# Performance work log

Hardware: AMD Instinct MI355X
Metric: run time of the kernel (lower is better)

The kernel has to match this reference:

```python
"""Bidirectional hybrid encoder trunk: DEPTH post-norm (DeepNorm) layers.

Each layer:
  z = x @ w_in  (single combined input projection, columns partitioned into
      [attention q | k | v | RG-LRU input | RG-LRU gelu gate | merge gate attn | merge gate rnn])
  branch A: banded-block sliding-window GQA (|i-j| <= 128) with partial rotary
            (first quarter of head dims, theta 5e5) and a learned per-head sink logit
  branch B: bidirectional RG-LRU (Griffin recurrent block): per-direction short
            width-4 depthwise conv (causal forward / anti-causal backward) and
            per-direction RG-LRU, directions summed, times gelu gate branch
  merge   : m = sigmoid(g_a) * (A @ w_proj_attn) + sigmoid(g_r) * (B @ w_proj_rnn)
  x <- LN(alpha * x + m @ w_out)
  channel mixer: GeGLU MLP with centred width-3 depthwise conv on the gate branch
  per-layer embedding: sigmoid(x @ w_ple_gate) * (p[i] @ w_ple)
  x <- LN(alpha * x + ffn(x) + ple)

Inputs: x (BATCH, SEQ, D_MODEL), p (DEPTH, BATCH, SEQ, 256), weights stacked over DEPTH.
Output: (BATCH, SEQ, D_MODEL).
"""
import jax, jax.numpy as jnp
from jax import lax
import numpy as np

D_MODEL = 1024
BATCH = 8
SEQ = 2048
DEPTH = 4

N_HEADS = 8
N_KV_HEADS = 2
HEAD_DIM = 128
Q_GROUP = N_HEADS // N_KV_HEADS
WINDOW = 128
BLOCK = 128
ROPE_THETA = 500000.0
ROPE_DIM = HEAD_DIM // 4
D_RNN = D_MODEL
N_RNN_BLOCKS = 4
RNN_BLOCK_W = D_RNN // N_RNN_BLOCKS
RNN_CONV_W = 4
RG_C = 8.0
D_FF = 3 * D_MODEL
FFN_CONV_W = 3
D_PLE = 256
LN_EPS = 1e-5
DN_ALPHA = (2 * DEPTH) ** 0.25
DN_BETA = (8 * DEPTH) ** -0.25

Q_WIDTH = N_HEADS * HEAD_DIM
KV_WIDTH = N_KV_HEADS * HEAD_DIM
IN_SIZES = (Q_WIDTH, KV_WIDTH, KV_WIDTH, D_RNN, D_RNN, D_MODEL, D_MODEL)
D_IN = sum(IN_SIZES)


def layer_norm(x, g, b):
    xf = x.astype(jnp.float32)
    mu = jnp.mean(xf, axis=-1, keepdims=True)
    var = jnp.mean(jnp.square(xf - mu), axis=-1, keepdims=True)
    y = (xf - mu) * lax.rsqrt(var + LN_EPS) * g.astype(jnp.float32) + b.astype(jnp.float32)
    return y.astype(x.dtype)


def rope_tables(seq_len, dtype):
    pos = jnp.arange(seq_len, dtype=jnp.float32)
    inv = ROPE_THETA ** (-jnp.arange(0, ROPE_DIM, 2, dtype=jnp.float32) / ROPE_DIM)
    ang = pos[:, None] * inv[None, :]
    return jnp.cos(ang).astype(dtype), jnp.sin(ang).astype(dtype)


def partial_rope(x, cos, sin):
    half = ROPE_DIM // 2
    x1, x2, rest = x[..., :half], x[..., half:ROPE_DIM], x[..., ROPE_DIM:]
    c = cos[None, :, None, :]
    s = sin[None, :, None, :]
    return jnp.concatenate([x1 * c - x2 * s, x2 * c + x1 * s, rest], axis=-1)


def band_blocks(t):
    bsz, s = t.shape[:2]
    nb = s // BLOCK
    tp = jnp.pad(t, ((0, 0), (BLOCK, BLOCK), (0, 0), (0, 0)))
    tb = tp.reshape(bsz, nb + 2, BLOCK, *t.shape[2:])
    return jnp.concatenate([tb[:, :-2], tb[:, 1:-1], tb[:, 2:]], axis=2)


def local_attention(q, k, v, sink):
    bsz, s = q.shape[:2]
    nb = s // BLOCK
    qb = q.reshape(bsz, nb, BLOCK, N_KV_HEADS, Q_GROUP, HEAD_DIM)
    kb = band_blocks(k)
    vb = band_blocks(v)
    logits = jnp.einsum('bnqhgd,bnkhd->bnhgqk', qb, kb,
                        preferred_element_type=jnp.float32) * (HEAD_DIM ** -0.5)
    qi = jnp.arange(BLOCK)[:, None]
    kj = jnp.arange(3 * BLOCK)[None, :]
    band = jnp.abs(kj - BLOCK - qi) <= WINDOW
    kpos = jnp.arange(nb)[:, None] * BLOCK - BLOCK + jnp.arange(3 * BLOCK)[None, :]
    in_range = (kpos >= 0) & (kpos < s)
    valid = band[None] & in_range[:, None, :]
    logits = jnp.where(valid[None, :, None, None], logits, -1e30)
    sink_col = jnp.broadcast_to(
        sink.astype(jnp.float32).reshape(1, 1, N_KV_HEADS, Q_GROUP, 1, 1),
        logits.shape[:-1] + (1,))
    probs = jax.nn.softmax(jnp.concatenate([logits, sink_col], axis=-1), axis=-1)[..., :-1]
    out = jnp.einsum('bnhgqk,bnkhd->bnqhgd', probs.astype(v.dtype), vb)
    return out.reshape(bsz, s, Q_WIDTH)


def directional_conv(x, w, b, reverse):
    kw = w.shape[0]
    s = x.shape[1]
    if reverse:
        xp = jnp.pad(x, ((0, 0), (0, kw - 1), (0, 0)))
        y = sum(w[k] * xp[:, k:k + s] for k in range(kw))
    else:
        xp = jnp.pad(x, ((0, 0), (kw - 1, 0), (0, 0)))
        y = sum(w[k] * xp[:, kw - 1 - k:kw - 1 - k + s] for k in range(kw))
    return y + b


def centred_conv(x, w, b):
    kw = w.shape[0]
    s = x.shape[1]
    pad = (kw - 1) // 2
    xp = jnp.pad(x, ((0, 0), (pad, pad), (0, 0)))
    return sum(w[k] * xp[:, k:k + s] for k in range(kw)) + b


def rg_lru(x, w_a, b_a, w_x, b_x, lam, reverse):
    bsz, s, c = x.shape
    xb = x.reshape(bsz, s, N_RNN_BLOCKS, RNN_BLOCK_W)
    gate_a = jax.nn.sigmoid(jnp.einsum('bsnc,ncd->bsnd', xb, w_a).reshape(bsz, s, c) + b_a)
    gate_x = jax.nn.sigmoid(jnp.einsum('bsnc,ncd->bsnd', xb, w_x).reshape(bsz, s, c) + b_x)
    log_a = -RG_C * gate_a.astype(jnp.float32) * jax.nn.softplus(-lam.astype(jnp.float32))
    a = jnp.exp(log_a)
    mult = jnp.sqrt(-jnp.expm1(2.0 * log_a))
    start = jnp.arange(s) == (s - 1 if reverse else 0)
    mult = jnp.where(start[None, :, None], 1.0, mult)
    u = x.astype(jnp.float32) * gate_x.astype(jnp.float32) * mult

    def combine(left, right):
        a_l, b_l = left
        a_r, b_r = right
        return a_l * a_r, a_r * b_l + b_r

    _, h = lax.associative_scan(combine, (a, u), reverse=reverse, axis=1)
    return h.astype(x.dtype)


def setup_inputs(seed: int = 0) -> dict:
    key = jax.random.key(seed)
    ks = jax.random.split(key, 32)
    f32 = jnp.float32
    L = DEPTH

    def nrm(k, shape, scale):
        return jax.random.normal(k, shape, f32) * scale

    rad = jax.random.uniform(ks[10], (L, 2, D_RNN), f32, 0.9, 0.999)
    return {
        "x": jax.random.normal(ks[0], (BATCH, SEQ, D_MODEL), f32),
        "p": jax.random.normal(ks[1], (DEPTH, BATCH, SEQ, D_PLE), f32),
        "ln_in_g": 1.0 + nrm(ks[2], (D_MODEL,), 0.02),
        "ln_in_b": nrm(ks[3], (D_MODEL,), 0.02),
        "w_in": nrm(ks[4], (L, D_MODEL, D_IN), D_MODEL ** -0.5),
        "attn_sink": nrm(ks[5], (L, N_HEADS), 0.5),
        "rnn_conv_w": nrm(ks[6], (L, 2, RNN_CONV_W, D_RNN), RNN_CONV_W ** -0.5),
        "rnn_conv_b": nrm(ks[7], (L, 2, D_RNN), 0.02),
        "rg_w_a": nrm(ks[8], (L, 2, N_RNN_BLOCKS, RNN_BLOCK_W, RNN_BLOCK_W), RNN_BLOCK_W ** -0.5),
        "rg_b_a": nrm(ks[9], (L, 2, D_RNN), 0.02),
        "rg_w_x": nrm(ks[11], (L, 2, N_RNN_BLOCKS, RNN_BLOCK_W, RNN_BLOCK_W), RNN_BLOCK_W ** -0.5),
        "rg_b_x": nrm(ks[12], (L, 2, D_RNN), 0.02),
        "rg_lambda": jnp.log(rad) - jnp.log1p(-rad),
        "w_proj_attn": nrm(ks[13], (L, Q_WIDTH, D_MODEL), Q_WIDTH ** -0.5),
        "w_proj_rnn": nrm(ks[14], (L, D_RNN, D_MODEL), D_RNN ** -0.5),
        "w_out": nrm(ks[15], (L, D_MODEL, D_MODEL), DN_BETA * D_MODEL ** -0.5),
        "ln1_g": 1.0 + nrm(ks[16], (L, D_MODEL), 0.02),
        "ln1_b": nrm(ks[17], (L, D_MODEL), 0.02),
        "w_up": nrm(ks[18], (L, D_MODEL, 2 * D_FF), D_MODEL ** -0.5),
        "ffn_conv_w": nrm(ks[19], (L, FFN_CONV_W, D_FF), FFN_CONV_W ** -0.5),
        "ffn_conv_b": nrm(ks[20], (L, D_FF), 0.02),
        "w_down": nrm(ks[21], (L, D_FF, D_MODEL), DN_BETA * D_FF ** -0.5),
        "w_ple": nrm(ks[22], (L, D_PLE, D_MODEL), DN_BETA * D_PLE ** -0.5),
        "w_ple_gate": nrm(ks[23], (L, D_MODEL, D_MODEL), D_MODEL ** -0.5),
        "ln2_g": 1.0 + nrm(ks[24], (L, D_MODEL), 0.02),
        "ln2_b": nrm(ks[25], (L, D_MODEL), 0.02),
    }


def reference(x, p, ln_in_g, ln_in_b, w_in, attn_sink, rnn_conv_w, rnn_conv_b,
              rg_w_a, rg_b_a, rg_w_x, rg_b_x, rg_lambda, w_proj_attn, w_proj_rnn,
              w_out, ln1_g, ln1_b, w_up, ffn_conv_w, ffn_conv_b, w_down,
              w_ple, w_ple_gate, ln2_g, ln2_b):
    bsz, s, _ = x.shape
    cos, sin = rope_tables(s, x.dtype)
    split_points = np.cumsum(IN_SIZES)[:-1].tolist()
    h = layer_norm(x, ln_in_g, ln_in_b)
    for i in range(DEPTH):
        z = h @ w_in[i]
        q, k, v, xr, yr, ga, gr = jnp.split(z, split_points, axis=-1)
        q = partial_rope(q.reshape(bsz, s, N_HEADS, HEAD_DIM), cos, sin)
        k = partial_rope(k.reshape(bsz, s, N_KV_HEADS, HEAD_DIM), cos, sin)
        v = v.reshape(bsz, s, N_KV_HEADS, HEAD_DIM)
        attn = local_attention(q, k, v, attn_sink[i])

        xf = directional_conv(xr, rnn_conv_w[i, 0], rnn_conv_b[i, 0], False)
        xb = directional_conv(xr, rnn_conv_w[i, 1], rnn_conv_b[i, 1], True)
        hr = (rg_lru(xf, rg_w_a[i, 0], rg_b_a[i, 0], rg_w_x[i, 0], rg_b_x[i, 0], rg_lambda[i, 0], False)
              + rg_lru(xb, rg_w_a[i, 1], rg_b_a[i, 1], rg_w_x[i, 1], rg_b_x[i, 1], rg_lambda[i, 1], True))
        rnn = hr * jax.nn.gelu(yr)

        merged = (jax.nn.sigmoid(ga) * (attn @ w_proj_attn[i])
                  + jax.nn.sigmoid(gr) * (rnn @ w_proj_rnn[i]))
        h = layer_norm(DN_ALPHA * h + merged @ w_out[i], ln1_g[i], ln1_b[i])

        gate, val = jnp.split(h @ w_up[i], 2, axis=-1)
        gate = centred_conv(gate, ffn_conv_w[i], ffn_conv_b[i])
        ffn = (jax.nn.gelu(gate) * val) @ w_down[i]
        ple = jax.nn.sigmoid(h @ w_ple_gate[i]) * (p[i] @ w_ple[i])
        h = layer_norm(DN_ALPHA * h + ffn + ple, ln2_g[i], ln2_b[i])
    return h
```

## Files before the change

### kernel.hip

```cpp
#include <hip/hip_runtime.h>
#include <hip/hip_cooperative_groups.h>
#include <cstdio>
#include <cstdint>
namespace cg = cooperative_groups;

#define LAS __attribute__((address_space(3)))
#define DI __device__ __forceinline__
typedef unsigned short bf16;
typedef short bf16x8 __attribute__((ext_vector_type(8)));
typedef float f32x4 __attribute__((ext_vector_type(4)));
typedef float f32x16 __attribute__((ext_vector_type(16)));
typedef unsigned u32x4 __attribute__((ext_vector_type(4)));
typedef unsigned u32x2 __attribute__((ext_vector_type(2)));
typedef __bf16 bf16x2_t __attribute__((ext_vector_type(2)));
typedef float f32x2_t __attribute__((ext_vector_type(2)));

constexpr int BATCH = 8, SEQ = 2048, D = 1024, DEPTH = 4, M = BATCH * SEQ;
constexpr int NH = 8, NKV = 2, HD = 128, DIN = 5632, DFF = 3072, DPLE = 256;
constexpr float LN_EPS = 1e-5f;
constexpr float DN_ALPHA = 1.6817928305074290f;
constexpr float LOG2E = 1.4426950408889634f;
constexpr float QSCALE = 0.08838834764831845f * LOG2E;

constexpr size_t MiB = 1u << 20;
// ... 148 lines not shown
#undef PG8_LDB
#undef PG8_MMA
#undef PG8_WAIT_V
#undef PG8_WAIT_L
#undef PG8_BAR
#undef PG8_SCHED
}
}
using pg8::Unit;
typedef f32x4 AccT[2][2][4][2];
#define EPI_ARGS const f32x4 (&acc)[2][2][4][2], const Unit& u, int wr, int wc, int fr, int fq
#define EPI_FOR_ROWS _Pragma("unroll") for (int ai = 0; ai < 2; ++ai) _Pragma("unroll") for (int m = 0; m < 4; ++m)
#define EPI_ROW (u.pm * 256 + ai * 128 + wr * 64 + m * 16 + fr)
#define EPI_V8(bj) { acc[ai][bj][m][0][0], acc[ai][bj][m][0][1], acc[ai][bj][m][0][2], acc[ai][bj][m][0][3], acc[ai][bj][m][1][0], acc[ai][bj][m][1][1], acc[ai][bj][m][1][2], acc[ai][bj][m][1][3] }

struct EpiIn {
    static constexpr bool AFTER_DRAIN = false;
    bf16* Z; const float* rope;
    DI void operator()(EPI_ARGS) const {
        const int pn = u.pn; size_t base; int ldc, colt, mode;
        if (pn < 4) { base = Z_Q; ldc = 1024; colt = pn * 256; mode = 0; }
        else if (pn == 4) { base = Z_K; ldc = 256; colt = 0; mode = 0; }
        else if (pn == 5) { base = Z_V; ldc = 256; colt = 0; mode = 1; }
        else { const int arr = (pn - 6) >> 2; base = (size_t)M * (1536 + 1024 * arr); ldc = 1024; colt = ((pn - 6) & 3) * 256; mode = arr == 0 ? 1 : (arr == 1 ? 2 : 3); }
        const float qs = pn < 4 ? QSCALE : 1.f;
        const bool rope_w = (mode == 0) && (wc == 0);
        EPI_FOR_ROWS {
            const int row = EPI_ROW;
            bf16* rowp = Z + base + (size_t)row * ldc + colt + wc * 32 + 8 * fq;
            f32x4 cs[4];
            if (rope_w) { const f32x4* rp = (const f32x4*)(rope + ((row & (SEQ - 1)) * 16 + 8 * (fq & 1)) * 2);
#pragma unroll
                for (int i = 0; i < 4; ++i) cs[i] = rp[i]; }
#pragma unroll
            for (int bj = 0; bj < 2; ++bj) {
                float v[8] = EPI_V8(bj);
                if (mode == 0) {
                    if (rope_w) {
#pragma unroll
                        for (int e = 0; e < 8; ++e) { const float pr = shx(v[e], 32, fq * 16 + fr); const float cc = cs[e >> 1][(e & 1) * 2], ss = cs[e >> 1][(e & 1) * 2 + 1];
                            v[e] = v[e] * cc + (fq < 2 ? -pr * ss : pr * ss); }
                    }
#pragma unroll
                    for (int e = 0; e < 8; ++e) v[e] *= qs;
                } else if (mode == 2) {
#pragma unroll
                    for (int e = 0; e < 8; ++e) v[e] = gelu_t(v[e]);
                } else if (mode == 3) {
#pragma unroll
                    for (int e = 0; e < 8; ++e) v[e] = sigm(v[e]);
                }
                *(u32x4*)(rowp + bj * 128) = pack8(v);
            }
        }
    }
};
struct EpiGate {
    static constexpr bool AFTER_DRAIN = false;
    const bf16* XFB; bf16* LA; bf16* U; const float* b_a; const float* b_x; const float* lam;
    DI void operator()(EPI_ARGS) const {
        const int dir = u.g >> 2, blk = u.g & 3;
        const int ch0 = blk * 256 + u.pn * 128 + wc * 32 + 8 * fq;
        float ba[8], bx[8], cl[8];
#pragma unroll
        for (int e = 0; e < 8; ++e) { ba[e] = b_a[dir * 1024 + ch0 + e]; bx[e] = b_x[dir * 1024 + ch0 + e];
            const float l = lam[dir * 1024 + ch0 + e]; cl[e] = -8.f * __builtin_amdgcn_logf(1.f + __builtin_amdgcn_exp2f(-LOG2E * l)); }
        EPI_FOR_ROWS {
            const int row = EPI_ROW; const int t = row & (SEQ - 1);
            const bool start = dir ? (t == SEQ - 1) : (t == 0);
            const size_t off = ((size_t)dir * M + row) * 1024 + ch0;
            float x[8]; unpack8(*(const u32x4*)(XFB + off), x);
            const float va[8] = EPI_V8(0); const float vx[8] = EPI_V8(1);
            float la[8], uu[8];
#pragma unroll
            for (int e = 0; e < 8; ++e) { const float ra = sigm(va[e] + ba[e]), gx = sigm(vx[e] + bx[e]); la[e] = ra * cl[e];
                const float mult = start ? 1.f : __builtin_amdgcn_sqrtf(fmaxf(1.f - __builtin_amdgcn_exp2f(2.f * la[e]), 0.f)); uu[e] = x[e] * gx * mult; }
            *(u32x4*)(LA + off) = pack8(la); *(u32x4*)(U + off) = pack8(uu);
            __builtin_amdgcn_sched_barrier(0);
        }
    }
};
enum { EP_PA = 0, EP_PR, EP_OUT, EP_PLE1, EP_PLE2, EP_DOWN, EP_UP };
template <int MODE> struct EpiX {
    static constexpr bool AFTER_DRAIN = false;
    float* F;
    float* TR;
    const bf16* S;
    bf16* O;
    DI void operator()(EPI_ARGS) const {
        EPI_FOR_ROWS {
            const int row = EPI_ROW;
#pragma unroll
            for (int bj = 0; bj < 2; ++bj) {
                const int col = u.pn * 256 + bj * 128 + wc * 32 + 8 * fq;
                float v[8] = EPI_V8(bj);
                if constexpr (MODE == EP_UP) { *(u32x4*)(O + (size_t)row * (2 * DFF) + col) = pack8(v); }
                else {
                    const size_t off = (size_t)row * 1024 + col;
                    if constexpr (MODE == EP_PA) { float s[8]; unpack8(*(const u32x4*)(S + off), s);
                        *(f32x4*)(F + off) = (f32x4){v[0] * s[0], v[1] * s[1], v[2] * s[2], v[3] * s[3]}; *(f32x4*)(F + off + 4) = (f32x4){v[4] * s[4], v[5] * s[5], v[6] * s[6], v[7] * s[7]}; }
                    if constexpr (MODE == EP_PR) { float s[8]; unpack8(*(const u32x4*)(S + off), s); const f32x4 t0 = *(const f32x4*)(F + off), t1 = *(const f32x4*)(F + off + 4);
                        float r[8] = {t0[0] + v[0] * s[0], t0[1] + v[1] * s[1], t0[2] + v[2] * s[2], t0[3] + v[3] * s[3], t1[0] + v[4] * s[4], t1[1] + v[5] * s[5], t1[2] + v[6] * s[6], t1[3] + v[7] * s[7]};
                        *(u32x4*)(O + off) = pack8(r); }
                    if constexpr (MODE == EP_OUT) { const f32x4 t0 = *(const f32x4*)(F + off), t1 = *(const f32x4*)(F + off + 4);
                        *(f32x4*)(F + off) = (f32x4){DN_ALPHA * t0[0] + v[0], DN_ALPHA * t0[1] + v[1], DN_ALPHA * t0[2] + v[2], DN_ALPHA * t0[3] + v[3]};
                        *(f32x4*)(F + off + 4) = (f32x4){DN_ALPHA * t1[0] + v[4], DN_ALPHA * t1[1] + v[5], DN_ALPHA * t1[2] + v[6], DN_ALPHA * t1[3] + v[7]}; }
                    if constexpr (MODE == EP_PLE1) { *(f32x4*)(F + off) = (f32x4){v[0], v[1], v[2], v[3]}; *(f32x4*)(F + off + 4) = (f32x4){v[4], v[5], v[6], v[7]}; }
                    if constexpr (MODE == EP_PLE2) { const f32x4 p0 = *(const f32x4*)(F + off), p1 = *(const f32x4*)(F + off + 4); const f32x4 t0 = *(const f32x4*)(TR + off), t1 = *(const f32x4*)(TR + off + 4);
                        *(f32x4*)(TR + off) = (f32x4){DN_ALPHA * t0[0] + sigm(v[0]) * p0[0], DN_ALPHA * t0[1] + sigm(v[1]) * p0[1], DN_ALPHA * t0[2] + sigm(v[2]) * p0[2], DN_ALPHA * t0[3] + sigm(v[3]) * p0[3]};
                        *(f32x4*)(TR + off + 4) = (f32x4){DN_ALPHA * t1[0] + sigm(v[4]) * p1[0], DN_ALPHA * t1[1] + sigm(v[5]) * p1[1], DN_ALPHA * t1[2] + sigm(v[6]) * p1[2], DN_ALPHA * t1[3] + sigm(v[7]) * p1[3]}; }
                    if constexpr (MODE == EP_DOWN) { const f32x4 t0 = *(const f32x4*)(F + off), t1 = *(const f32x4*)(F + off + 4);
                        *(f32x4*)(F + off) = (f32x4){t0[0] + v[0], t0[1] + v[1], t0[2] + v[2], t0[3] + v[3]}; *(f32x4*)(F + off + 4) = (f32x4){t1[0] + v[4], t1[1] + v[5], t1[2] + v[6], t1[3] + v[7]}; }
                }
            }
            if constexpr (MODE == EP_PLE2 || MODE == EP_PR) __builtin_amdgcn_sched_barrier(0);
            else if constexpr (MODE != EP_UP && MODE != EP_PLE1) { if (m & 1) __builtin_amdgcn_sched_barrier(0); }
        }
    }
};

struct EpiLn {
    static constexpr bool AFTER_DRAIN = true;
    float* trunk; bf16* HB; const float* g; const float* bt; unsigned long long* X; unsigned* cnt; float scale;
    DI void operator()(EPI_ARGS) const {}
    DI void fused(f32x4 (&acc)[2][2][4][2], const Unit& u, int wr, int wc, int fr, int fq, LAS unsigned char* lds, int tid) const {
        LAS f32x2_t* P = (LAS f32x2_t*)lds;
        LAS f32x2_t* Sst = (LAS f32x2_t*)(lds + 8192);
        const int lane = fq * 16 + fr;
        const int col0 = u.pn * 256 + wc * 32 + 8 * fq;
        EPI_FOR_ROWS {
            const int row = EPI_ROW; float s1 = 0.f, s2 = 0.f;
#pragma unroll
            for (int bj = 0; bj < 2; ++bj) { const float* tp = trunk + (size_t)row * 1024 + col0 + bj * 128;
#pragma unroll
                for (int n = 0; n < 2; ++n) { const f32x4 t = *(const f32x4*)(tp + 4 * n); f32x4 y = acc[ai][bj][m][n] + scale * t; acc[ai][bj][m][n] = y;
                    s1 += (y[0] + y[1]) + (y[2] + y[3]); s2 += (y[0] * y[0] + y[1] * y[1]) + (y[2] * y[2] + y[3] * y[3]); } }
            s1 += shx(s1, 16, lane); s2 += shx(s2, 16, lane); s1 += shx(s1, 32, lane); s2 += shx(s2, 32, lane);
            if (fq == 0) P[(ai * 128 + wr * 64 + m * 16 + fr) * 4 + wc] = (f32x2_t){s1, s2};
            if (m & 1) __builtin_amdgcn_sched_barrier(0);
        }
        LDS_WAIT(); __builtin_amdgcn_s_barrier(); asm volatile("" ::: "memory");
        unsigned long long* slot = X + ((size_t)u.pm * 256 + (tid & 255)) * 4;
        if (tid < 256) { const f32x2_t a = P[tid * 4 + 0], b = P[tid * 4 + 1], c2 = P[tid * 4 + 2], d = P[tid * 4 + 3];
            const float t1 = (a.x + b.x) + (c2.x + d.x), t2 = (a.y + b.y) + (c2.y + d.y);
            __hip_atomic_store(slot + u.pn, ((unsigned long long)__float_as_uint(t2) << 32) | __float_as_uint(t1), __ATOMIC_RELAXED, __HIP_MEMORY_SCOPE_AGENT); }
        asm volatile("s_waitcnt vmcnt(0)" ::: "memory"); __builtin_amdgcn_s_barrier(); asm volatile("" ::: "memory");
        if (tid == 0) {
            __hip_atomic_fetch_add(cnt + u.pm * 16, 1u, __ATOMIC_RELAXED, __HIP_MEMORY_SCOPE_AGENT);
            unsigned sp = 0; while (__hip_atomic_load(cnt + u.pm * 16, __ATOMIC_RELAXED, __HIP_MEMORY_SCOPE_AGENT) < 4u) { __builtin_amdgcn_s_sleep(1); if (++sp > (1u << 22)) break; }
            __builtin_amdgcn_fence(__ATOMIC_ACQUIRE, "agent"); asm volatile("s_waitcnt vmcnt(0)" ::: "memory");
        }
        __builtin_amdgcn_s_barrier(); asm volatile("" ::: "memory");
        if (tid < 256) { float t1 = 0.f, t2 = 0.f;
#pragma unroll
            for (int j = 0; j < 4; ++j) { const unsigned long long v = __hip_atomic_load(slot + j, __ATOMIC_RELAXED, __HIP_MEMORY_SCOPE_AGENT); t1 += __uint_as_float((unsigned)v); t2 += __uint_as_float((unsigned)(v >> 32)); }
            const float mean = t1 * (1.f / D), var = fmaxf(t2 * (1.f / D) - mean * mean, 0.f);
            Sst[tid] = (f32x2_t){mean, __builtin_amdgcn_rsqf(var + LN_EPS)}; }
        LDS_WAIT(); __builtin_amdgcn_s_barrier(); asm volatile("" ::: "memory");
        f32x4 gg[2][2], bb[2][2];
#pragma unroll
        for (int bj = 0; bj < 2; ++bj)
#pragma unroll
// ... 102 lines not shown
    const int k0 = 64 * kb, n0 = 32 * nb;
#pragma unroll 8
    for (int i = 0; i < 32; ++i) { const int kk = 2 * i + (lane >> 5); scr[kk * 33 + (lane & 31)] = W[(size_t)(k0 + kk) * N + n0 + (lane & 31)]; }
    LDS_WAIT(); asm volatile("" ::: "memory");
    const int c = lane & 7;
#pragma unroll
    for (int j = 0; j < 4; ++j) { const int n = (lane >> 3) + 8 * j; const LAS float* s = scr + (8 * c) * 33 + n;
        u32x4 o; o.x = pk2(s[0 * 33], s[1 * 33]); o.y = pk2(s[2 * 33], s[3 * 33]); o.z = pk2(s[4 * 33], s[5 * 33]); o.w = pk2(s[6 * 33], s[7 * 33]);
        const int nn = n0 + n; const int row = rowmode == 0 ? nn : ((nn >> 7) * 256 + (rowmode - 1) * 128 + (nn & 127));
        *(u32x4*)(WT + (size_t)row * ldt + k0 + 8 * c) = o; if (dup) *(u32x4*)(WT + (size_t)row * ldt + 1024 + k0 + 8 * c) = o; }
    LDS_WAIT(); asm volatile("" ::: "memory");
}
struct InPtrs { const float* in[26]; };
typedef const __attribute__((address_space(4))) unsigned char* kptr_t;
#define INP(i) (*(const float* const __attribute__((address_space(4)))*)(kp + 8 * (i)))
enum { CJ_IN = 1, CJ_G = 2, CJ_PA = 4, CJ_PR = 8, CJ_O = 16, CJ_UP = 32, CJ_DN = 64, CJ_PLE = 128, CJ_PG = 256, CJ_P = 512, CJ_ALL = 1023 };
DI void convert_layer(kptr_t kp, unsigned char* ws, int l, int mask, LAS unsigned char* lds, int gw, int NGW, int wave, int lane) {
    LAS float* scr = (LAS float*)(lds + wave * 8448);
    bf16* Wb = (bf16*)(ws + WS_W);
    if (mask & CJ_IN) for (int r = gw; r < 16 * 176; r += NGW) tr_item(INP(4) + (size_t)l * D * DIN, DIN, Wb + W_IN, D, 0, 0, scr, r / 176, r % 176, lane);
    if (mask & CJ_G) for (int r = gw; r < 512; r += NGW) { const int x = r >> 8, rr = r & 255, g = rr >> 5, q = rr & 31;
        tr_item(INP(x ? 10 : 8) + ((size_t)l * 8 + g) * 65536, 256, Wb + W_G + (size_t)g * 512 * 256, 256, 1 + x, 0, scr, q / 8, q % 8, lane); }
    if (mask & CJ_PA) for (int r = gw; r < 512; r += NGW) tr_item(INP(13) + (size_t)l * D * D, D, Wb + W_PA, D, 0, 0, scr, r / 32, r % 32, lane);
    if (mask & CJ_PR) for (int r = gw; r < 512; r += NGW) tr_item(INP(14) + (size_t)l * D * D, D, Wb + W_PR, 2 * D, 0, 1, scr, r / 32, r % 32, lane);
    if (mask & CJ_O) for (int r = gw; r < 512; r += NGW) tr_item(INP(15) + (size_t)l * D * D, D, Wb + W_O, D, 0, 0, scr, r / 32, r % 32, lane);
    if (mask & CJ_UP) for (int r = gw; r < 16 * 192; r += NGW) { const int kb = r / 192, nb = r % 192, hf = nb >= 96;
        tr_item(INP(18) + (size_t)l * D * 2 * DFF + hf * DFF, 2 * DFF, Wb + W_UP, D, 1 + hf, 0, scr, kb, nb - hf * 96, lane); }
    if (mask & CJ_DN) for (int r = gw; r < 48 * 32; r += NGW) tr_item(INP(21) + (size_t)l * DFF * D, D, Wb + W_DN, DFF, 0, 0, scr, r / 32, r % 32, lane);
    if (mask & CJ_PLE) for (int r = gw; r < 4 * 32; r += NGW) tr_item(INP(22) + (size_t)l * DPLE * D, D, Wb + W_PLE, DPLE, 0, 0, scr, r / 32, r % 32, lane);
    if (mask & CJ_PG) for (int r = gw; r < 512; r += NGW) tr_item(INP(23) + (size_t)l * D * D, D, Wb + W_PG, D, 0, 0, scr, r / 32, r % 32, lane);
    if (mask & CJ_P) {
        const float* P = INP(1) + (size_t)l * M * DPLE; bf16* PB = (bf16*)(ws + WS_PB);
        for (size_t i = (size_t)gw * 64 + lane; i < (size_t)M * DPLE / 8; i += (size_t)NGW * 64) {
            const f32x4 a = ((const f32x4*)P)[2 * i], b = ((const f32x4*)P)[2 * i + 1];
            ((u32x4*)PB)[i] = (u32x4){pk2(a.x, a.y), pk2(a.z, a.w), pk2(b.x, b.y), pk2(b.z, b.w)};
        }
    }
}
DI void rope_table(float* rope, int gtid, int nthr) {
    for (int i = gtid; i < SEQ * 16; i += nthr) {
        const int pos = i >> 4, j = i & 15;
        const float inv = exp2f(-(float)j * (18.931568569324174f / 16.0f));
        const float ang = (float)pos * inv;
        const double rev = (double)ang * 0.15915494309189535; const float fr = (float)(rev - floor(rev));
        rope[2 * i] = __builtin_amdgcn_cosf(fr); rope[2 * i + 1] = __builtin_amdgcn_sinf(fr);
    }
}
// ... 96 lines not shown
                for (int i = 0; i < 16; ++i) o[dd][i] *= alpha;
#pragma unroll
            for (int j = 0; j < 4; ++j)
#pragma unroll
                for (int s2 = 0; s2 < 2; ++s2) {
                    u32x4 pw; pw.x = pk2(s[j][8 * s2 + 0], s[j][8 * s2 + 1]); pw.y = pk2(s[j][8 * s2 + 2], s[j][8 * s2 + 3]); pw.z = pk2(s[j][8 * s2 + 4], s[j][8 * s2 + 5]); pw.w = pk2(s[j][8 * s2 + 6], s[j][8 * s2 + 7]);
                    const bf16x8 pf = __builtin_bit_cast(bf16x8, pw);
#pragma unroll
                    for (int dd = 0; dd < 4; ++dd) { const LAS unsigned char* vp = Vt + (dd * 32 + l32) * 264 + (j * 32 + 16 * s2 + 4 * h) * 2;
                        const u32x2 lo = *(const LAS u32x2*)vp, hi = *(const LAS u32x2*)(vp + 16);
                        const u32x4 vw = {lo.x, lo.y, hi.x, hi.y};
                        o[dd] = __builtin_amdgcn_mfma_f32_32x32x16_bf16(__builtin_bit_cast(bf16x8, vw), pf, o[dd], 0, 0, 0); }
                }
        }
        const float inv = __builtin_amdgcn_rcpf(lrun);
        bf16* op = att + qrow * 1024 + hq * 128;
#pragma unroll
        for (int dd = 0; dd < 4; ++dd)
#pragma unroll
            for (int i4 = 0; i4 < 4; ++i4) { const int d0 = dd * 32 + 8 * i4 + 4 * h;
                *(u32x2*)(op + d0) = (u32x2){pk2(o[dd][4 * i4] * inv, o[dd][4 * i4 + 1] * inv), pk2(o[dd][4 * i4 + 2] * inv, o[dd][4 * i4 + 3] * inv)}; }
    }
}
DI void scan_phase(const int wid_s, LAS unsigned char* lds, const bf16* LA, const bf16* U, const bf16* gy, bf16* HG, int c, int G) {
    const int tid = get_tid(wid_s); const int w = wid_s, lane = tid & 63, cp = lane & 31, half = lane >> 5, sgi = 2 * w + half;
    LAS float* sP = (LAS float*)lds; LAS float* sH = sP + 16 * 64;
    for (int it = c; it < 256; it += G) {
        const int cgp = it & 15, dir = (it >> 4) & 1, b = it >> 5;
        const int ch = cgp * 64 + cp * 2;
        const size_t rb = (size_t)b * SEQ;
        const bf16* la = LA + ((size_t)dir * M + rb) * 1024 + ch; const bf16* uu = U + ((size_t)dir * M + rb) * 1024 + ch;
        const bf16* gp = gy + rb * 1024 + ch; bf16* hp = HG + rb * 2048 + dir * 1024 + ch;
        const int sbase = sgi * 128;
        float P0 = 1.f, P1 = 1.f, H0 = 0.f, H1 = 0.f;
        for (int j0 = 0; j0 < 128; j0 += 8) {
            unsigned lv[8], uv[8];
#pragma unroll
            for (int j = 0; j < 8; ++j) { const int sidx = sbase + j0 + j; const int t = dir ? (SEQ - 1 - sidx) : sidx; lv[j] = *(const unsigned*)(la + (size_t)t * 1024); uv[j] = *(const unsigned*)(uu + (size_t)t * 1024); }
#pragma unroll
            for (int j = 0; j < 8; ++j) { const float a0 = __builtin_amdgcn_exp2f(bflo(lv[j])), a1 = __builtin_amdgcn_exp2f(bfhi(lv[j]));
                H0 = a0 * H0 + bflo(uv[j]); H1 = a1 * H1 + bfhi(uv[j]); P0 *= a0; P1 *= a1; }
        }
        __syncthreads();
        sP[sgi * 64 + cp * 2] = P0; sP[sgi * 64 + cp * 2 + 1] = P1; sH[sgi * 64 + cp * 2] = H0; sH[sgi * 64 + cp * 2 + 1] = H1;
        __syncthreads();
        float c0 = 0.f, c1 = 0.f;
        for (int s = 0; s < sgi; ++s) { c0 = sP[s * 64 + cp * 2] * c0 + sH[s * 64 + cp * 2]; c1 = sP[s * 64 + cp * 2 + 1] * c1 + sH[s * 64 + cp * 2 + 1]; }
        H0 = c0; H1 = c1;
        for (int j0 = 0; j0 < 128; j0 += 8) {
            unsigned lv[8], uv[8], gv[8];
#pragma unroll
            for (int j = 0; j < 8; ++j) { const int sidx = sbase + j0 + j; const int t = dir ? (SEQ - 1 - sidx) : sidx; lv[j] = *(const unsigned*)(la + (size_t)t * 1024); uv[j] = *(const unsigned*)(uu + (size_t)t * 1024); gv[j] = *(const unsigned*)(gp + (size_t)t * 1024); }
#pragma unroll
            for (int j = 0; j < 8; ++j) { const int sidx = sbase + j0 + j; const int t = dir ? (SEQ - 1 - sidx) : sidx;
                const float a0 = __builtin_amdgcn_exp2f(bflo(lv[j])), a1 = __builtin_amdgcn_exp2f(bfhi(lv[j]));
                H0 = a0 * H0 + bflo(uv[j]); H1 = a1 * H1 + bfhi(uv[j]);
                *(unsigned*)(hp + (size_t)t * 2048) = pk2(H0 * bflo(gv[j]), H1 * bfhi(gv[j])); }
        }
    }
}
#define XB_TMO      128
#define XB_XCNT(j)  (256  + 64 * (j))
#define XB_XSUB(j)  (1280 + 64 * (j))
#define XB_XGEN(j)  (2304 + 64 * (j))
#define XB_TOP      3328
#define XB_TOPGEN   3392
#define XCD_BAR_WORDS 3456
#define XB_SPIN_CAP (1u << 18)

__device__ __forceinline__ unsigned xb_ld(unsigned* p)              { return __hip_atomic_load(p, __ATOMIC_RELAXED, __HIP_MEMORY_SCOPE_AGENT); }
__device__ __forceinline__ unsigned xb_add(unsigned* p, unsigned v) { return __hip_atomic_fetch_add(p, v, __ATOMIC_RELAXED, __HIP_MEMORY_SCOPE_AGENT); }
__device__ __forceinline__ unsigned xb_xcc_id() { return (unsigned)__builtin_amdgcn_s_getreg((3 << 11) | 20) & 0xFu; }
#define XB_SPIN(cond, bar) do { unsigned _sp = 0; while (cond) { __builtin_amdgcn_s_sleep(1); \
    if ((++_sp & 255u) == 0u) { if (xb_ld(&(bar)[XB_TMO])) break; if (_sp > XB_SPIN_CAP) { atomicAdd(&(bar)[XB_TMO], 1u); break; } } } } while (0)

struct XcdBarrier {
    unsigned* bar; unsigned x;
    volatile LAS unsigned* st;
};

// ... 102 lines not shown
            EpiIn E{Z, rope};
            pg8::gemm_phase(lds, wid_s, D, D, S, E);
        } break;
        case 1: CASE_ON(1) {
            attn_phase(wid_s, lds, Z + Z_Q, Z + Z_K, Z + Z_V, ATT, INP(5) + l * NH, c, G);
            conv_phase(wid_s, Z + Z_XR, XFB, INP(6) + (size_t)l * 2 * 4 * D, INP(7) + (size_t)l * 2 * D, c, G);
            __syncthreads();
            const int lane = get_tid(wid_s) & 63;
            if (l > 0) convert_layer(kp, ws, l, CJ_DN, lds, gw, NGW, wave, lane);
            if (l + 1 < DEPTH) convert_layer(kp, ws, l + 1, CJ_IN, lds, gw, NGW, wave, lane);
        } break;
        case 2: CASE_ON(2) {
            pg8::GateOrder S{G, c, (const char*)XFB, (const char*)(Wb + W_G)};
            EpiGate E{XFB, LAb, UB, INP(9) + (size_t)l * 2 * D, INP(11) + (size_t)l * 2 * D, INP(12) + (size_t)l * 2 * D};
            pg8::gemm_phase(lds, wid_s, 256, 1024, S, E);
        } break;
        case 3: CASE_ON(3) {
            scan_phase(wid_s, lds, LAb, UB, Z + Z_GY, HG, c, G);
            __syncthreads();
            if (l + 1 < DEPTH) convert_layer(kp, ws, l + 1, CJ_G, lds, gw, NGW, wave, get_tid(wid_s) & 63);
        } break;
        case 4: CASE_ON(4) {
            { pg8::TileOrder S; S.init(M, D, G, c, ATT, D, Wb + W_PA, D); EpiX<EP_PA> E{T, nullptr, Z + Z_SA, nullptr}; pg8::gemm_phase(lds, wid_s, D, D, S, E); }
            { pg8::TileOrder S; S.init(M, D, G, c, HG, 2 * D, Wb + W_PR, 2 * D); EpiX<EP_PR> E{T, nullptr, Z + Z_SR, HB}; pg8::gemm_phase(lds, wid_s, 2 * D, 2 * D, S, E); }
        } break;
        case 5: CASE_ON(5) {
            pg8::TileOrder S; S.init(M, D, G, c, HB, D, Wb + W_O, D);
            EpiLn E{trunk, HB, INP(16) + (size_t)l * D, INP(17) + (size_t)l * D, (unsigned long long*)(ws + WS_ATT + 16 * MiB), (unsigned*)(ws + WS_CNT) + (2 * l) * 1024, DN_ALPHA};
            pg8::gemm_phase(lds, wid_s, D, D, S, E);
        } break;
        case 6: CASE_ON(6) {
            pg8::TileOrder S; S.init(M, 2 * DFF, G, c, HB, D, Wb + W_UP, D);
            EpiUpG E{ACT, SIDE, INP(19) + (size_t)l * 3 * DFF, INP(20) + (size_t)l * DFF, (LAS float*)(lds + 131072 + 1024)};
            pg8::gemm_phase(lds, wid_s, D, D, S, E);
        } break;
        case 7: CASE_ON(7) {
            geglu_fix(wid_s, ACT, SIDE, INP(19) + (size_t)l * 3 * DFF, INP(20) + (size_t)l * DFF, c, G);
            { pg8::TileOrder S; S.init(M, D, G, c, PB, DPLE, Wb + W_PLE, DPLE); EpiX<EP_PLE1> E{T, nullptr, nullptr, nullptr}; pg8::gemm_phase(lds, wid_s, DPLE, DPLE, S, E); }
            { pg8::TileOrder S; S.init(M, D, G, c, HB, D, Wb + W_PG, D); EpiX<EP_PLE2> E{T, trunk, nullptr, nullptr}; pg8::gemm_phase(lds, wid_s, D, D, S, E); }
            if (l + 1 < DEPTH) convert_layer(kp, ws, l + 1, CJ_PA | CJ_PR | CJ_O, lds, gw, NGW, wave, get_tid(wid_s) & 63);
        } break;
        case 8: CASE_ON(8) {
            pg8::TileOrder S; S.init(M, D, G, c, ACT, DFF, Wb + W_DN, DFF);
            EpiLn E{trunk, HB, INP(24) + (size_t)l * D, INP(25) + (size_t)l * D, (unsigned long long*)(ws + WS_ATT + 16 * MiB), (unsigned*)(ws + WS_CNT) + (2 * l + 1) * 1024, 1.f};
            pg8::gemm_phase(lds, wid_s, DFF, DFF, S, E);
            __syncthreads();
            if (l + 1 < DEPTH) convert_layer(kp, ws, l + 1, CJ_UP | CJ_PLE | CJ_PG | CJ_P, lds, gw, NGW, wave, get_tid(wid_s) & 63);
// ... 29 lines not shown
```

Baseline: 4.416 ms.

## Sum bidirectional RG-LRU in scan, halve rnn projection K, prefetch epilogue loads

The scan phase now processes both directions in a single thread, using 16-step segments with an LDS carry pass. It sums the forward and backward hidden states and applies the gelu gate itself, so HG holds one D-wide tensor rather than two concatenated ones. This halves the K dimension of the w_proj_rnn GEMM and its weight conversion. The sqrt(1-a^2) input normalization moves from the gate epilogue into the scan, and the gelu on the gate branch moves out of the input-projection epilogue. The gate epilogue now computes both sigmoids with one shared reciprocal. The EpiX and LayerNorm epilogues double-buffer their global reads of residual, side and trunk data. These changes add register pressure and rework the scan's synchronization.

```diff
diff --git a/kernel.hip b/kernel.hip
--- a/kernel.hip
+++ b/kernel.hip
@@ -194,7 +194,7 @@
         if (pn < 4) { base = Z_Q; ldc = 1024; colt = pn * 256; mode = 0; }
         else if (pn == 4) { base = Z_K; ldc = 256; colt = 0; mode = 0; }
         else if (pn == 5) { base = Z_V; ldc = 256; colt = 0; mode = 1; }
-        else { const int arr = (pn - 6) >> 2; base = (size_t)M * (1536 + 1024 * arr); ldc = 1024; colt = ((pn - 6) & 3) * 256; mode = arr == 0 ? 1 : (arr == 1 ? 2 : 3); }
+        else { const int arr = (pn - 6) >> 2; base = (size_t)M * (1536 + 1024 * arr); ldc = 1024; colt = ((pn - 6) & 3) * 256; mode = arr <= 1 ? 1 : 3; }
         const float qs = pn < 4 ? QSCALE : 1.f;
         const bool rope_w = (mode == 0) && (wc == 0);
         EPI_FOR_ROWS {
@@ -235,62 +235,69 @@
         const int ch0 = blk * 256 + u.pn * 128 + wc * 32 + 8 * fq;
         float ba[8], bx[8], cl[8];
 #pragma unroll
-        for (int e = 0; e < 8; ++e) { ba[e] = b_a[dir * 1024 + ch0 + e]; bx[e] = b_x[dir * 1024 + ch0 + e];
+        for (int e = 0; e < 8; ++e) { ba[e] = -LOG2E * b_a[dir * 1024 + ch0 + e]; bx[e] = -LOG2E * b_x[dir * 1024 + ch0 + e];
             const float l = lam[dir * 1024 + ch0 + e]; cl[e] = -8.f * __builtin_amdgcn_logf(1.f + __builtin_amdgcn_exp2f(-LOG2E * l)); }
+        u32x4 xw[2][4];
+        EPI_FOR_ROWS xw[ai][m] = *(const u32x4*)(XFB + ((size_t)dir * M + EPI_ROW) * 1024 + ch0);
         EPI_FOR_ROWS {
-            const int row = EPI_ROW; const int t = row & (SEQ - 1);
-            const bool start = dir ? (t == SEQ - 1) : (t == 0);
+            const int row = EPI_ROW;
             const size_t off = ((size_t)dir * M + row) * 1024 + ch0;
-            float x[8]; unpack8(*(const u32x4*)(XFB + off), x);
+            float x[8]; unpack8(xw[ai][m], x);
             const float va[8] = EPI_V8(0); const float vx[8] = EPI_V8(1);
             float la[8], uu[8];
 #pragma unroll
-            for (int e = 0; e < 8; ++e) { const float ra = sigm(va[e] + ba[e]), gx = sigm(vx[e] + bx[e]); la[e] = ra * cl[e];
-                const float mult = start ? 1.f : __builtin_amdgcn_sqrtf(fmaxf(1.f - __builtin_amdgcn_exp2f(2.f * la[e]), 0.f)); uu[e] = x[e] * gx * mult; }
+            for (int e = 0; e < 8; ++e) {
+                const float ea = 1.f + __builtin_amdgcn_exp2f(fminf(-LOG2E * va[e] + ba[e], 60.f)), ex = 1.f + __builtin_amdgcn_exp2f(fminf(-LOG2E * vx[e] + bx[e], 60.f));
+                const float r = __builtin_amdgcn_rcpf(ea * ex);
+                la[e] = (r * ex) * cl[e]; uu[e] = x[e] * (r * ea); }
             *(u32x4*)(LA + off) = pack8(la); *(u32x4*)(U + off) = pack8(uu);
             __builtin_amdgcn_sched_barrier(0);
         }
     }
 };
-enum { EP_PA = 0, EP_PR, EP_OUT, EP_PLE1, EP_PLE2, EP_DOWN, EP_UP };
+enum { EP_PA = 0, EP_PR, EP_PLE1, EP_PLE2 };
 template <int MODE> struct EpiX {
     static constexpr bool AFTER_DRAIN = false;
     float* F;
     float* TR;
     const bf16* S;
     bf16* O;
+    struct RowIn { f32x4 t[2][2]; f32x4 r[2][2]; u32x4 s[2]; };
+    DI void load(RowIn& in, size_t off0) const {
+#pragma unroll
+        for (int bj = 0; bj < 2; ++bj) { const size_t off = off0 + bj * 128;
+            if constexpr (MODE == EP_PA || MODE == EP_PR) in.s[bj] = *(const u32x4*)(S + off);
+            if constexpr (MODE == EP_PR || MODE == EP_PLE2) { in.t[bj][0] = *(const f32x4*)(F + off); in.t[bj][1] = *(const f32x4*)(F + off + 4); }
+            if constexpr (MODE == EP_PLE2) { in.r[bj][0] = *(const f32x4*)(TR + off); in.r[bj][1] = *(const f32x4*)(TR + off + 4); } }
+    }
     DI void operator()(EPI_ARGS) const {
-        EPI_FOR_ROWS {
-            const int row = EPI_ROW;
+        const size_t base = (size_t)(u.pm * 256 + wr * 64 + fr) * 1024 + u.pn * 256 + wc * 32 + 8 * fq;
+        RowIn buf[2];
+        if constexpr (MODE != EP_PLE1) load(buf[0], base);
+#pragma unroll
+        for (int it = 0; it < 8; ++it) {
+            const int ai = it >> 2, m = it & 3;
+            const size_t off0 = base + (size_t)(ai * 128 + m * 16) * 1024;
+            if constexpr (MODE != EP_PLE1) { if (it + 1 < 8) load(buf[(it + 1) & 1], base + (size_t)(((it + 1) >> 2) * 128 + ((it + 1) & 3) * 16) * 1024); }
+            const RowIn& in = buf[it & 1];
 #pragma unroll
             for (int bj = 0; bj < 2; ++bj) {
-                const int col = u.pn * 256 + bj * 128 + wc * 32 + 8 * fq;
+                const size_t off = off0 + bj * 128;
                 float v[8] = EPI_V8(bj);
-                if constexpr (MODE == EP_UP) { *(u32x4*)(O + (size_t)row * (2 * DFF) + col) = pack8(v); }
-                else {
-                    const size_t off = (size_t)row * 1024 + col;
-                    if constexpr (MODE == EP_PA) { float s[8]; unpack8(*(const u32x4*)(S + off), s);
-                        *(f32x4*)(F + off) = (f32x4){v[0] * s[0], v[1] * s[1], v[2] * s[2], v[3] * s[3]}; *(f32x4*)(F + off + 4) = (f32x4){v[4] * s[4], v[5] * s[5], v[6] * s[6], v[7] * s[7]}; }
-                    if constexpr (MODE == EP_PR) { float s[8]; unpack8(*(const u32x4*)(S + off), s); const f32x4 t0 = *(const f32x4*)(F + off), t1 = *(const f32x4*)(F + off + 4);
-                        float r[8] = {t0[0] + v[0] * s[0], t0[1] + v[1] * s[1], t0[2] + v[2] * s[2], t0[3] + v[3] * s[3], t1[0] + v[4] * s[4], t1[1] + v[5] * s[5], t1[2] + v[6] * s[6], t1[3] + v[7] * s[7]};
-                        *(u32x4*)(O + off) = pack8(r); }
-                    if constexpr (MODE == EP_OUT) { const f32x4 t0 = *(const f32x4*)(F + off), t1 = *(const f32x4*)(F + off + 4);
-                        *(f32x4*)(F + off) = (f32x4){DN_ALPHA * t0[0] + v[0], DN_ALPHA * t0[1] + v[1], DN_ALPHA * t0[2] + v[2], DN_ALPHA * t0[3] + v[3]};
-                        *(f32x4*)(F + off + 4) = (f32x4){DN_ALPHA * t1[0] + v[4], DN_ALPHA * t1[1] + v[5], DN_ALPHA * t1[2] + v[6], DN_ALPHA * t1[3] + v[7]}; }
-                    if constexpr (MODE == EP_PLE1) { *(f32x4*)(F + off) = (f32x4){v[0], v[1], v[2], v[3]}; *(f32x4*)(F + off + 4) = (f32x4){v[4], v[5], v[6], v[7]}; }
-                    if constexpr (MODE == EP_PLE2) { const f32x4 p0 = *(const f32x4*)(F + off), p1 = *(const f32x4*)(F + off + 4); const f32x4 t0 = *(const f32x4*)(TR + off), t1 = *(const f32x4*)(TR + off + 4);
-                        *(f32x4*)(TR + off) = (f32x4){DN_ALPHA * t0[0] + sigm(v[0]) * p0[0], DN_ALPHA * t0[1] + sigm(v[1]) * p0[1], DN_ALPHA * t0[2] + sigm(v[2]) * p0[2], DN_ALPHA * t0[3] + sigm(v[3]) * p0[3]};
-                        *(f32x4*)(TR + off + 4) = (f32x4){DN_ALPHA * t1[0] + sigm(v[4]) * p1[0], DN_ALPHA * t1[1] + sigm(v[5]) * p1[1], DN_ALPHA * t1[2] + sigm(v[6]) * p1[2], DN_ALPHA * t1[3] + sigm(v[7]) * p1[3]}; }
-                    if constexpr (MODE == EP_DOWN) { const f32x4 t0 = *(const f32x4*)(F + off), t1 = *(const f32x4*)(F + off + 4);
-                        *(f32x4*)(F + off) = (f32x4){t0[0] + v[0], t0[1] + v[1], t0[2] + v[2], t0[3] + v[3]}; *(f32x4*)(F + off + 4) = (f32x4){t1[0] + v[4], t1[1] + v[5], t1[2] + v[6], t1[3] + v[7]}; }
-                }
+                if constexpr (MODE == EP_PA) { float sg[8]; unpack8(in.s[bj], sg);
+                    *(f32x4*)(F + off) = (f32x4){v[0] * sg[0], v[1] * sg[1], v[2] * sg[2], v[3] * sg[3]}; *(f32x4*)(F + off + 4) = (f32x4){v[4] * sg[4], v[5] * sg[5], v[6] * sg[6], v[7] * sg[7]}; }
+                if constexpr (MODE == EP_PR) { float sg[8]; unpack8(in.s[bj], sg); const f32x4 t0 = in.t[bj][0], t1 = in.t[bj][1];
+                    float r[8] = {t0[0] + v[0] * sg[0], t0[1] + v[1] * sg[1], t0[2] + v[2] * sg[2], t0[3] + v[3] * sg[3], t1[0] + v[4] * sg[4], t1[1] + v[5] * sg[5], t1[2] + v[6] * sg[6], t1[3] + v[7] * sg[7]};
+                    *(u32x4*)(O + off) = pack8(r); }
+                if constexpr (MODE == EP_PLE1) { *(f32x4*)(F + off) = (f32x4){v[0], v[1], v[2], v[3]}; *(f32x4*)(F + off + 4) = (f32x4){v[4], v[5], v[6], v[7]}; }
+                if constexpr (MODE == EP_PLE2) { const f32x4 p0 = in.t[bj][0], p1 = in.t[bj][1], t0 = in.r[bj][0], t1 = in.r[bj][1];
+                    *(f32x4*)(TR + off) = (f32x4){DN_ALPHA * t0[0] + sigm(v[0]) * p0[0], DN_ALPHA * t0[1] + sigm(v[1]) * p0[1], DN_ALPHA * t0[2] + sigm(v[2]) * p0[2], DN_ALPHA * t0[3] + sigm(v[3]) * p0[3]};
+                    *(f32x4*)(TR + off + 4) = (f32x4){DN_ALPHA * t1[0] + sigm(v[4]) * p1[0], DN_ALPHA * t1[1] + sigm(v[5]) * p1[1], DN_ALPHA * t1[2] + sigm(v[6]) * p1[2], DN_ALPHA * t1[3] + sigm(v[7]) * p1[3]}; }
             }
-            if constexpr (MODE == EP_PLE2 || MODE == EP_PR) __builtin_amdgcn_sched_barrier(0);
-            else if constexpr (MODE != EP_UP && MODE != EP_PLE1) { if (m & 1) __builtin_amdgcn_sched_barrier(0); }
+            if constexpr (MODE != EP_PLE1) __builtin_amdgcn_sched_barrier(0);
         }
     }
 };
-
 struct EpiLn {
     static constexpr bool AFTER_DRAIN = true;
     float* trunk; bf16* HB; const float* g; const float* bt; unsigned long long* X; unsigned* cnt; float scale;
@@ -300,16 +307,28 @@
         LAS f32x2_t* Sst = (LAS f32x2_t*)(lds + 8192);
         const int lane = fq * 16 + fr;
         const int col0 = u.pn * 256 + wc * 32 + 8 * fq;
-        EPI_FOR_ROWS {
-            const int row = EPI_ROW; float s1 = 0.f, s2 = 0.f;
-#pragma unroll
-            for (int bj = 0; bj < 2; ++bj) { const float* tp = trunk + (size_t)row * 1024 + col0 + bj * 128;
-#pragma unroll
-                for (int n = 0; n < 2; ++n) { const f32x4 t = *(const f32x4*)(tp + 4 * n); f32x4 y = acc[ai][bj][m][n] + scale * t; acc[ai][bj][m][n] = y;
-                    s1 += (y[0] + y[1]) + (y[2] + y[3]); s2 += (y[0] * y[0] + y[1] * y[1]) + (y[2] * y[2] + y[3] * y[3]); } }
+        const float* tbase = trunk + (size_t)(u.pm * 256 + wr * 64 + fr) * 1024 + col0;
+        f32x4 tb[2][2][2];
+#pragma unroll
+        for (int bj = 0; bj < 2; ++bj)
+#pragma unroll
+            for (int n = 0; n < 2; ++n) tb[0][bj][n] = *(const f32x4*)(tbase + bj * 128 + 4 * n);
+#pragma unroll
+        for (int it = 0; it < 8; ++it) {
+            const int ai = it >> 2, m = it & 3; float s1 = 0.f, s2 = 0.f;
+            if (it + 1 < 8) { const float* tp = tbase + (size_t)(((it + 1) >> 2) * 128 + ((it + 1) & 3) * 16) * 1024;
+#pragma unroll
+                for (int bj = 0; bj < 2; ++bj)
+#pragma unroll
+                    for (int n = 0; n < 2; ++n) tb[(it + 1) & 1][bj][n] = *(const f32x4*)(tp + bj * 128 + 4 * n); }
+#pragma unroll
+            for (int bj = 0; bj < 2; ++bj)
+#pragma unroll
+                for (int n = 0; n < 2; ++n) { const f32x4 y = acc[ai][bj][m][n] + scale * tb[it & 1][bj][n]; acc[ai][bj][m][n] = y;
+                    s1 += (y[0] + y[1]) + (y[2] + y[3]); s2 += (y[0] * y[0] + y[1] * y[1]) + (y[2] * y[2] + y[3] * y[3]); }
             s1 += shx(s1, 16, lane); s2 += shx(s2, 16, lane); s1 += shx(s1, 32, lane); s2 += shx(s2, 32, lane);
             if (fq == 0) P[(ai * 128 + wr * 64 + m * 16 + fr) * 4 + wc] = (f32x2_t){s1, s2};
-            if (m & 1) __builtin_amdgcn_sched_barrier(0);
+            __builtin_amdgcn_sched_barrier(0);
         }
         LDS_WAIT(); __builtin_amdgcn_s_barrier(); asm volatile("" ::: "memory");
         unsigned long long* slot = X + ((size_t)u.pm * 256 + (tid & 255)) * 4;
@@ -458,7 +477,7 @@
     if (mask & CJ_G) for (int r = gw; r < 512; r += NGW) { const int x = r >> 8, rr = r & 255, g = rr >> 5, q = rr & 31;
         tr_item(INP(x ? 10 : 8) + ((size_t)l * 8 + g) * 65536, 256, Wb + W_G + (size_t)g * 512 * 256, 256, 1 + x, 0, scr, q / 8, q % 8, lane); }
     if (mask & CJ_PA) for (int r = gw; r < 512; r += NGW) tr_item(INP(13) + (size_t)l * D * D, D, Wb + W_PA, D, 0, 0, scr, r / 32, r % 32, lane);
-    if (mask & CJ_PR) for (int r = gw; r < 512; r += NGW) tr_item(INP(14) + (size_t)l * D * D, D, Wb + W_PR, 2 * D, 0, 1, scr, r / 32, r % 32, lane);
+    if (mask & CJ_PR) for (int r = gw; r < 512; r += NGW) tr_item(INP(14) + (size_t)l * D * D, D, Wb + W_PR, D, 0, 0, scr, r / 32, r % 32, lane);
     if (mask & CJ_O) for (int r = gw; r < 512; r += NGW) tr_item(INP(15) + (size_t)l * D * D, D, Wb + W_O, D, 0, 0, scr, r / 32, r % 32, lane);
     if (mask & CJ_UP) for (int r = gw; r < 16 * 192; r += NGW) { const int kb = r / 192, nb = r % 192, hf = nb >= 96;
         tr_item(INP(18) + (size_t)l * D * 2 * DFF + hf * DFF, 2 * DFF, Wb + W_UP, D, 1 + hf, 0, scr, kb, nb - hf * 96, lane); }
@@ -601,40 +620,68 @@
                 *(u32x2*)(op + d0) = (u32x2){pk2(o[dd][4 * i4] * inv, o[dd][4 * i4 + 1] * inv), pk2(o[dd][4 * i4 + 2] * inv, o[dd][4 * i4 + 3] * inv)}; }
     }
 }
-DI void scan_phase(const int wid_s, LAS unsigned char* lds, const bf16* LA, const bf16* U, const bf16* gy, bf16* HG, int c, int G) {
-    const int tid = get_tid(wid_s); const int w = wid_s, lane = tid & 63, cp = lane & 31, half = lane >> 5, sgi = 2 * w + half;
-    LAS float* sP = (LAS float*)lds; LAS float* sH = sP + 16 * 64;
-    for (int it = c; it < 256; it += G) {
-        const int cgp = it & 15, dir = (it >> 4) & 1, b = it >> 5;
-        const int ch = cgp * 64 + cp * 2;
-        const size_t rb = (size_t)b * SEQ;
-        const bf16* la = LA + ((size_t)dir * M + rb) * 1024 + ch; const bf16* uu = U + ((size_t)dir * M + rb) * 1024 + ch;
-        const bf16* gp = gy + rb * 1024 + ch; bf16* hp = HG + rb * 2048 + dir * 1024 + ch;
-        const int sbase = sgi * 128;
-        float P0 = 1.f, P1 = 1.f, H0 = 0.f, H1 = 0.f;
-        for (int j0 = 0; j0 < 128; j0 += 8) {
-            unsigned lv[8], uv[8];
-#pragma unroll
-            for (int j = 0; j < 8; ++j) { const int sidx = sbase + j0 + j; const int t = dir ? (SEQ - 1 - sidx) : sidx; lv[j] = *(const unsigned*)(la + (size_t)t * 1024); uv[j] = *(const unsigned*)(uu + (size_t)t * 1024); }
-#pragma unroll
-            for (int j = 0; j < 8; ++j) { const float a0 = __builtin_amdgcn_exp2f(bflo(lv[j])), a1 = __builtin_amdgcn_exp2f(bfhi(lv[j]));
-                H0 = a0 * H0 + bflo(uv[j]); H1 = a1 * H1 + bfhi(uv[j]); P0 *= a0; P1 *= a1; }
+DI void scan_step8(const u32x4 lw, const u32x4 uw, const bool start, float (&H)[8], float (&P)[8]) {
+    float la[8], ux[8]; unpack8(lw, la); unpack8(uw, ux);
+#pragma unroll
+    for (int e = 0; e < 8; ++e) { const float a = __builtin_amdgcn_exp2f(la[e]); const float mlt = start ? 1.f : __builtin_amdgcn_sqrtf(fmaxf(1.f - a * a, 0.f)); H[e] = a * H[e] + ux[e] * mlt; P[e] *= a; }
+}
+DI void scan_phase(const int wid_s, LAS unsigned char* lds, const bf16* LA, const bf16* U, const bf16* yr, bf16* HG, int c, int G) {
+    const int tid = get_tid(wid_s); const int q = tid & 3, seg = tid >> 2;
+    LAS float* sP = (LAS float*)lds;
+    LAS float* sH = sP + 2 * 128 * 32;
+    LAS float* sC = sH + 2 * 128 * 32;
+    for (int L = c; L < 256; L += G) {
+        const int it = (L & 7) * 32 + (L >> 3);
+        const int b = it >> 5, ch = (it & 31) * 32 + q * 8;
+        const size_t r0 = (size_t)b * SEQ + seg * 16;
+        const bf16* laf = LA + r0 * 1024 + ch; const bf16* uxf = U + r0 * 1024 + ch;
+        const bf16* lab = laf + (size_t)M * 1024; const bf16* uxb = uxf + (size_t)M * 1024;
+        float Hf[8], Pf[8], Hb[8], Pb[8];
+#pragma unroll
+        for (int e = 0; e < 8; ++e) { Hf[e] = 0.f; Pf[e] = 1.f; Hb[e] = 0.f; Pb[e] = 1.f; }
+#pragma unroll 1
+        for (int j0 = 0; j0 < 16; j0 += 4) {
+            u32x4 lf[4], uf[4], lb[4], ub[4];
+#pragma unroll
+            for (int j = 0; j < 4; ++j) { lf[j] = *(const u32x4*)(laf + (size_t)(j0 + j) * 1024); uf[j] = *(const u32x4*)(uxf + (size_t)(j0 + j) * 1024);
+                lb[j] = *(const u32x4*)(lab + (size_t)(15 - j0 - j) * 1024); ub[j] = *(const u32x4*)(uxb + (size_t)(15 - j0 - j) * 1024); }
+#pragma unroll
+            for (int j = 0; j < 4; ++j) { scan_step8(lf[j], uf[j], (seg == 0) && (j0 + j == 0), Hf, Pf); scan_step8(lb[j], ub[j], (seg == 127) && (j0 + j == 0), Hb, Pb); }
         }
         __syncthreads();
-        sP[sgi * 64 + cp * 2] = P0; sP[sgi * 64 + cp * 2 + 1] = P1; sH[sgi * 64 + cp * 2] = H0; sH[sgi * 64 + cp * 2 + 1] = H1;
+#pragma unroll
+        for (int e = 0; e < 8; ++e) { sP[(0 * 128 + seg) * 32 + q * 8 + e] = Pf[e]; sH[(0 * 128 + seg) * 32 + q * 8 + e] = Hf[e]; sP[(1 * 128 + seg) * 32 + q * 8 + e] = Pb[e]; sH[(1 * 128 + seg) * 32 + q * 8 + e] = Hb[e]; }
         __syncthreads();
-        float c0 = 0.f, c1 = 0.f;
-        for (int s = 0; s < sgi; ++s) { c0 = sP[s * 64 + cp * 2] * c0 + sH[s * 64 + cp * 2]; c1 = sP[s * 64 + cp * 2 + 1] * c1 + sH[s * 64 + cp * 2 + 1]; }
-        H0 = c0; H1 = c1;
-        for (int j0 = 0; j0 < 128; j0 += 8) {
-            unsigned lv[8], uv[8], gv[8];
-#pragma unroll
-            for (int j = 0; j < 8; ++j) { const int sidx = sbase + j0 + j; const int t = dir ? (SEQ - 1 - sidx) : sidx; lv[j] = *(const unsigned*)(la + (size_t)t * 1024); uv[j] = *(const unsigned*)(uu + (size_t)t * 1024); gv[j] = *(const unsigned*)(gp + (size_t)t * 1024); }
-#pragma unroll
-            for (int j = 0; j < 8; ++j) { const int sidx = sbase + j0 + j; const int t = dir ? (SEQ - 1 - sidx) : sidx;
-                const float a0 = __builtin_amdgcn_exp2f(bflo(lv[j])), a1 = __builtin_amdgcn_exp2f(bfhi(lv[j]));
-                H0 = a0 * H0 + bflo(uv[j]); H1 = a1 * H1 + bfhi(uv[j]);
-                *(unsigned*)(hp + (size_t)t * 2048) = pk2(H0 * bflo(gv[j]), H1 * bfhi(gv[j])); }
+        if (tid < 64) { const int dir = tid >> 5, cc = tid & 31; float C = 0.f;
+            for (int s2 = 0; s2 < 128; ++s2) { const int sg = dir ? 127 - s2 : s2; sC[(dir * 128 + sg) * 32 + cc] = C; C = sP[(dir * 128 + sg) * 32 + cc] * C + sH[(dir * 128 + sg) * 32 + cc]; } }
+        __syncthreads();
+#pragma unroll
+        for (int e = 0; e < 8; ++e) { Hf[e] = sC[(0 * 128 + seg) * 32 + q * 8 + e]; Hb[e] = sC[(1 * 128 + seg) * 32 + q * 8 + e]; }
+        unsigned hfp[16][4];
+#pragma unroll
+        for (int j0 = 0; j0 < 16; j0 += 4) {
+            u32x4 lf[4], uf[4];
+#pragma unroll
+            for (int j = 0; j < 4; ++j) { lf[j] = *(const u32x4*)(laf + (size_t)(j0 + j) * 1024); uf[j] = *(const u32x4*)(uxf + (size_t)(j0 + j) * 1024); }
+#pragma unroll
+            for (int j = 0; j < 4; ++j) { scan_step8(lf[j], uf[j], (seg == 0) && (j0 + j == 0), Hf, Pf);
+                hfp[j0 + j][0] = pk2(Hf[0], Hf[1]); hfp[j0 + j][1] = pk2(Hf[2], Hf[3]); hfp[j0 + j][2] = pk2(Hf[4], Hf[5]); hfp[j0 + j][3] = pk2(Hf[6], Hf[7]); }
+            __builtin_amdgcn_sched_barrier(0);
+        }
+        const bf16* yp = yr + r0 * 1024 + ch; bf16* hp = HG + r0 * 1024 + ch;
+#pragma unroll
+        for (int j0 = 0; j0 < 16; j0 += 4) {
+            u32x4 lb[4], ub[4], yv[4];
+#pragma unroll
+            for (int j = 0; j < 4; ++j) { const int tt = 15 - j0 - j; lb[j] = *(const u32x4*)(lab + (size_t)tt * 1024); ub[j] = *(const u32x4*)(uxb + (size_t)tt * 1024); yv[j] = *(const u32x4*)(yp + (size_t)tt * 1024); }
+#pragma unroll
+            for (int j = 0; j < 4; ++j) { const int tt = 15 - j0 - j; scan_step8(lb[j], ub[j], (seg == 127) && (j0 + j == 0), Hb, Pb);
+                float y[8], o[8]; unpack8(yv[j], y);
+                const float hf[8] = {bflo(hfp[tt][0]), bfhi(hfp[tt][0]), bflo(hfp[tt][1]), bfhi(hfp[tt][1]), bflo(hfp[tt][2]), bfhi(hfp[tt][2]), bflo(hfp[tt][3]), bfhi(hfp[tt][3])};
+#pragma unroll
+                for (int e = 0; e < 8; ++e) o[e] = (hf[e] + Hb[e]) * gelu_t(y[e]);
+                *(u32x4*)(hp + (size_t)tt * 1024) = pack8(o); }
+            __builtin_amdgcn_sched_barrier(0);
         }
     }
 }
@@ -783,7 +830,7 @@
         } break;
         case 4: CASE_ON(4) {
             { pg8::TileOrder S; S.init(M, D, G, c, ATT, D, Wb + W_PA, D); EpiX<EP_PA> E{T, nullptr, Z + Z_SA, nullptr}; pg8::gemm_phase(lds, wid_s, D, D, S, E); }
-            { pg8::TileOrder S; S.init(M, D, G, c, HG, 2 * D, Wb + W_PR, 2 * D); EpiX<EP_PR> E{T, nullptr, Z + Z_SR, HB}; pg8::gemm_phase(lds, wid_s, 2 * D, 2 * D, S, E); }
+            { pg8::TileOrder S; S.init(M, D, G, c, HG, D, Wb + W_PR, D); EpiX<EP_PR> E{T, nullptr, Z + Z_SR, HB}; pg8::gemm_phase(lds, wid_s, D, D, S, E); }
         } break;
         case 5: CASE_ON(5) {
             pg8::TileOrder S; S.init(M, D, G, c, HB, D, Wb + W_O, D);
```

After: 4.294 ms. -2.8%, faster.
